# Optimization experiments

Measured on AMD Instinct MI355X. Metric: run time of the kernel, lower is better.

The kernel has to match this reference:

```python
import math
import jax, jax.numpy as jnp
from jax import lax

D_MODEL = 1024
BATCH = 2
SEQ = 8192
DEPTH = 4
DEC_BATCH = 32
DEC_SEQ = 8
PAST_LEN = 8192

N_A_LAYERS = DEPTH // 2
N_B_LAYERS = DEPTH - N_A_LAYERS
EXPAND = 2
D_INNER = EXPAND * D_MODEL
SSM_HEADDIM = 64
SSM_HEADS = D_INNER // SSM_HEADDIM
SSM_GROUPS = 4
D_STATE = 128
CONV_K = 4
CONV_DIM = D_INNER + 2 * SSM_GROUPS * D_STATE
SSD_CHUNK = 128
M_IN_DIM = D_INNER + CONV_DIM + SSM_HEADS
ATT_HEAD_DIM = 64
ATT_HEADS = D_MODEL // ATT_HEAD_DIM
ATT_KV_HEADS = 4
ATT_REP = ATT_HEADS // ATT_KV_HEADS
DILATION_GROUPS = ((128, 1), (512, 4), (2048, 16))
N_DGROUPS = len(DILATION_GROUPS)
ATT_WIDTH = ATT_HEADS * ATT_HEAD_DIM
KV_DIM = 2 * N_DGROUPS * ATT_KV_HEADS * ATT_HEAD_DIM
Q_BLOCK = 128
ROPE_THETA = 10000.0
PLE_DIM = 256
EPS = 1e-6


def rms_norm(x, w):
    xf = x.astype(jnp.float32)
    y = xf * lax.rsqrt(jnp.mean(xf * xf, axis=-1, keepdims=True) + EPS)
    return (y * w.astype(jnp.float32)).astype(x.dtype)


def rope(x, pos):
    half = x.shape[-1] // 2
    inv = 1.0 / (ROPE_THETA ** (jnp.arange(half, dtype=jnp.float32) / half))
    ang = pos.astype(jnp.float32)[:, None] * inv[None, :]
    ang = ang.reshape((ang.shape[0],) + (1,) * (x.ndim - 3) + (half,))
    cos, sin = jnp.cos(ang), jnp.sin(ang)
    xf = x.astype(jnp.float32)
    x1, x2 = xf[..., :half], xf[..., half:]
    return jnp.concatenate([x1 * cos - x2 * sin, x2 * cos + x1 * sin], axis=-1).astype(x.dtype)


def ssd(x, dt, A, B, C, h0, chunk):
    b, L, nh, p = x.shape
    g, n = B.shape[2], B.shape[3]
    r = nh // g
    c = L // chunk
    f32 = jnp.float32
    x = x.astype(f32).reshape(b, c, chunk, g, r, p)
    dt = dt.astype(f32).reshape(b, c, chunk, g, r)
    B = B.astype(f32).reshape(b, c, chunk, g, n)
    C = C.astype(f32).reshape(b, c, chunk, g, n)
    acum = jnp.cumsum(dt * A.reshape(g, r), axis=2)
    causal = jnp.tril(jnp.ones((chunk, chunk), dtype=bool))
    seg = acum[:, :, :, None] - acum[:, :, None, :]
    decay_ls = jnp.exp(jnp.where(causal[None, None, :, :, None, None], seg, -jnp.inf))
    xdt = x * dt[..., None]
    cb = jnp.einsum('bclgn,bcsgn->bclsg', C, B)
    y_diag = jnp.einsum('bclsgr,bcsgrp->bclgrp', cb[..., None] * decay_ls, xdt)
    decay_end = jnp.exp(acum[:, :, -1:] - acum)
    states = jnp.einsum('bcsgn,bcsgrp->bcgrpn', B, xdt * decay_end[..., None])
    chunk_decay = jnp.exp(acum[:, :, -1])

    def step(h, inp):
        dec, st = inp
        return h * dec[..., None, None] + st, h

    h_final, h_in = lax.scan(step, h0.astype(f32).reshape(b, g, r, p, n),
                             (jnp.moveaxis(chunk_decay, 1, 0), jnp.moveaxis(states, 1, 0)))
    y_off = jnp.einsum('bclgn,cbgrpn->bclgrp', C, h_in) * jnp.exp(acum)[..., None]
    y = (y_diag + y_off).reshape(b, L, nh, p)
    return y, h_final.reshape(b, nh, p, n)


def mamba_mixer(u, conv_state, ssm_state, in_w, conv_w, conv_b, dt_bias, A_log, d_skip, norm_w, out_w):
    b, L, _ = u.shape
    proj = u @ in_w
    z = proj[..., :D_INNER]
    xbc = proj[..., D_INNER:D_INNER + CONV_DIM]
    dt_raw = proj[..., D_INNER + CONV_DIM:]
    xpad = jnp.concatenate([conv_state.astype(xbc.dtype), xbc], axis=1)
    new_conv = xpad[:, xpad.shape[1] - (CONV_K - 1):]
    acc = conv_b + xpad[:, 0:L] * conv_w[0]
    for k in range(1, CONV_K):
        acc = acc + xpad[:, k:k + L] * conv_w[k]
    xbc = jax.nn.silu(acc)
    xs = xbc[..., :D_INNER]
    Bm = xbc[..., D_INNER:D_INNER + SSM_GROUPS * D_STATE].reshape(b, L, SSM_GROUPS, D_STATE)
    Cm = xbc[..., D_INNER + SSM_GROUPS * D_STATE:].reshape(b, L, SSM_GROUPS, D_STATE)
    dt = jax.nn.softplus((dt_raw + dt_bias).astype(jnp.float32))
    A = -jnp.exp(A_log.astype(jnp.float32))
    xh = xs.reshape(b, L, SSM_HEADS, SSM_HEADDIM)
    y, h = ssd(xh, dt, A, Bm, Cm, ssm_state, math.gcd(L, SSD_CHUNK))
    y = y + xh.astype(jnp.float32) * d_skip.astype(jnp.float32)[:, None]
    y = y.reshape(b, L, D_INNER) * jax.nn.silu(z.astype(jnp.float32))
    yg = y.reshape(b, L, SSM_GROUPS, D_INNER // SSM_GROUPS)
    yg = yg * lax.rsqrt(jnp.mean(yg * yg, axis=-1, keepdims=True) + EPS)
    y = yg.reshape(b, L, D_INNER) * norm_w.astype(jnp.float32)
    return y.astype(u.dtype) @ out_w, new_conv, h.astype(ssm_state.dtype)


def shared_kv(h, pos, kv_norm_w, kv_w, k_norm_w):
    b, L, _ = h.shape
    kv = (rms_norm(h, kv_norm_w) @ kv_w).reshape(b, L, 2, N_DGROUPS, ATT_KV_HEADS, ATT_HEAD_DIM)
    k = rope(rms_norm(kv[:, :, 0], k_norm_w), pos)
    return k, kv[:, :, 1]


def dilated_attend(q, kv_groups, rows_groups):
    b, Lq = q.shape[:2]
    outs, lses = [], []
    for gi in range(N_DGROUPS):
        window, dil = DILATION_GROUPS[gi]
        k, v = kv_groups[gi]
        n_keys = window // dil + 1
        idx = rows_groups[gi][:, None] - dil * jnp.arange(n_keys, dtype=jnp.int32)[None, :]
        valid = idx >= 0
        idx = jnp.maximum(idx, 0)
        kg = jnp.take(k, idx, axis=1)
        vg = jnp.take(v, idx, axis=1)
        qg = q[:, :, gi].reshape(b, Lq, ATT_KV_HEADS, ATT_REP, ATT_HEAD_DIM)
        s = jnp.einsum('bqkrd,bqjkd->bqkrj', qg, kg).astype(jnp.float32)
        s = jnp.where(valid[None, :, None, None, :], s, -jnp.inf)
        lse = jax.nn.logsumexp(s, axis=-1)
        pr = jnp.exp(s - lse[..., None])
        o = jnp.einsum('bqkrj,bqjkd->bqkrd', pr.astype(vg.dtype), vg)
        outs.append(o.astype(jnp.float32))
        lses.append(lse)
    wts = jax.nn.softmax(jnp.stack(lses, axis=0), axis=0)
    o = jnp.sum(jnp.stack(outs, axis=0) * wts[..., None], axis=0)
    return o.reshape(b, Lq, ATT_HEADS, ATT_HEAD_DIM)


def prompt_attend(q, k, v):
    b, L = q.shape[:2]
    nb = L // Q_BLOCK
    kvs = [(k[:, :, g], v[:, :, g]) for g in range(N_DGROUPS)]
    qb = jnp.moveaxis(q.reshape((b, nb, Q_BLOCK) + q.shape[2:]), 1, 0)
    starts = jnp.arange(nb, dtype=jnp.int32) * Q_BLOCK

    def blk(args):
        qi, st = args
        rows = st + jnp.arange(Q_BLOCK, dtype=jnp.int32)
        return dilated_attend(qi, kvs, [rows] * N_DGROUPS)

    o = lax.map(blk, (qb, starts))
    return jnp.moveaxis(o, 0, 1).reshape(b, L, ATT_HEADS, ATT_HEAD_DIM)


def attn_mixer(u, pos, attend, in_w, q_norm_w, out_w):
    b, L, _ = u.shape
    proj = u @ in_w
    q = proj[..., :N_DGROUPS * ATT_WIDTH].reshape(b, L, N_DGROUPS, ATT_HEADS, ATT_HEAD_DIM)
    gate = proj[..., N_DGROUPS * ATT_WIDTH:]
    q = rope(rms_norm(q, q_norm_w), pos) * (ATT_HEAD_DIM ** -0.5)
    o = attend(q)
    y = o.reshape(b, L, ATT_WIDTH) * jax.nn.silu(gate.astype(jnp.float32))
    return y.astype(u.dtype) @ out_w


def ple_add(h, p_i, ple_w_i, gate_w_i, ple_norm_i):
    gate = jax.nn.sigmoid((rms_norm(h, ple_norm_i) @ gate_w_i).astype(jnp.float32))
    return h + (gate * (p_i @ ple_w_i).astype(jnp.float32)).astype(h.dtype)


def trunk(x, p, pos, conv_states, ssm_states, make_attend, W):
    h = x
    new_conv, new_ssm = [], []
    k_sh, v_sh, attend = None, None, None
    for i in range(DEPTH):
        if i < N_A_LAYERS:
            u = rms_norm(h, W['norm_w'][i])
            out, c_new, s_new = mamba_mixer(u, conv_states[i], ssm_states[i], W['m_in_w'][i], W['m_conv_w'][i],
                                            W['m_conv_b'][i], W['m_dt_bias'][i], W['m_A_log'][i], W['m_D'][i],
                                            W['m_norm_w'][i], W['m_out_w'][i])
            new_conv.append(c_new)
            new_ssm.append(s_new)
        else:
            if i == N_A_LAYERS:
                k_sh, v_sh = shared_kv(h, pos, W['kv_norm_w'], W['kv_w'], W['k_norm_w'])
                attend = make_attend(k_sh, v_sh)
            j = i - N_A_LAYERS
            u = rms_norm(h, W['norm_w'][i])
            out = attn_mixer(u, pos, attend, W['a_in_w'][j], W['a_q_norm_w'][j], W['a_out_w'][j])
        h = h + out
        h = ple_add(h, p[i], W['ple_w'][i], W['ple_gate_w'][i], W['ple_norm_w'][i])
    return h, jnp.stack(new_conv, axis=0), jnp.stack(new_ssm, axis=0), k_sh, v_sh


def setup_inputs(seed: int = 0) -> dict:
    key = jax.random.key(seed)
    ks = jax.random.split(key, 32)
    f32 = jnp.float32

    def nrm(k, shape):
        return jax.random.normal(k, shape, f32)

    dt0 = jnp.exp(jax.random.uniform(ks[0], (N_A_LAYERS, SSM_HEADS), f32) * (math.log(0.1) - math.log(0.001)) + math.log(0.001))
    dt_bias = dt0 + jnp.log(-jnp.expm1(-dt0))
    A_log = jnp.log(jax.random.uniform(ks[1], (N_A_LAYERS, SSM_HEADS), f32, 1.0, 16.0))
    win_len = [min(w, PAST_LEN) for (w, _) in DILATION_GROUPS]
    return {
        'x_prompt': nrm(ks[2], (BATCH, SEQ, D_MODEL)),
        'x_sample': nrm(ks[3], (DEC_BATCH, DEC_SEQ, D_MODEL)),
        'state_ssm': 0.1 * nrm(ks[4], (N_A_LAYERS, DEC_BATCH, SSM_HEADS, SSM_HEADDIM, D_STATE)),
        'state_conv': nrm(ks[5], (N_A_LAYERS, DEC_BATCH, CONV_K - 1, CONV_DIM)),
        'cache_kv_g1': nrm(ks[6], (DEC_BATCH, win_len[0], 2, ATT_KV_HEADS, ATT_HEAD_DIM)),
        'cache_kv_g2': nrm(ks[7], (DEC_BATCH, win_len[1], 2, ATT_KV_HEADS, ATT_HEAD_DIM)),
        'cache_kv_g3': nrm(ks[8], (DEC_BATCH, win_len[2], 2, ATT_KV_HEADS, ATT_HEAD_DIM)),
        'p_prompt': nrm(ks[9], (DEPTH, BATCH, SEQ, PLE_DIM)),
        'p_sample': nrm(ks[10], (DEPTH, DEC_BATCH, DEC_SEQ, PLE_DIM)),
        'norm_w': 1.0 + 0.02 * nrm(ks[11], (DEPTH, D_MODEL)),
        'm_in_w': nrm(ks[12], (N_A_LAYERS, D_MODEL, M_IN_DIM)) * D_MODEL ** -0.5,
        'm_conv_w': nrm(ks[13], (N_A_LAYERS, CONV_K, CONV_DIM)) * CONV_K ** -0.5,
        'm_conv_b': 0.02 * nrm(ks[14], (N_A_LAYERS, CONV_DIM)),
        'm_dt_bias': dt_bias,
        'm_A_log': A_log,
# ... rest of the reference not shown
```

## Files before the change

### kernel.hip

```cpp
#include <hip/hip_runtime.h>
#include <cstdio>
#include <cstdint>

#define LAS __attribute__((address_space(3)))
#define RLX_AGENT __ATOMIC_RELAXED, __HIP_MEMORY_SCOPE_AGENT
typedef unsigned short bf16;
typedef float f32x4 __attribute__((ext_vector_type(4)));
typedef float f32x2 __attribute__((ext_vector_type(2)));
typedef unsigned u32x4 __attribute__((ext_vector_type(4)));
typedef unsigned u32x2 __attribute__((ext_vector_type(2)));
typedef short bf16x8 __attribute__((ext_vector_type(8)));
typedef __bf16 bf16x2_t __attribute__((ext_vector_type(2)));

__device__ __forceinline__ unsigned pk2(float lo, float hi) { f32x2 v = {lo, hi}; bf16x2_t b = __builtin_convertvector(v, bf16x2_t); return __builtin_bit_cast(unsigned, b); }
__device__ __forceinline__ float bflo(unsigned u) { return __uint_as_float(u << 16); }
__device__ __forceinline__ float bfhi(unsigned u) { return __uint_as_float(u & 0xffff0000u); }
__device__ __forceinline__ float bf1(bf16 h) { return __uint_as_float(((unsigned)h) << 16); }
__device__ __forceinline__ void unpack8(const u32x4 v, float* f) { f[0] = bflo(v.x); f[1] = bfhi(v.x); f[2] = bflo(v.y); f[3] = bfhi(v.y); f[4] = bflo(v.z); f[5] = bfhi(v.z); f[6] = bflo(v.w); f[7] = bfhi(v.w); }
__device__ __forceinline__ u32x4 pack8(const float* f) { u32x4 v; v.x = pk2(f[0], f[1]); v.y = pk2(f[2], f[3]); v.z = pk2(f[4], f[5]); v.w = pk2(f[6], f[7]); return v; }
__device__ __forceinline__ float silu_f(float x) { return x / (1.f + __expf(-x)); }
__device__ __forceinline__ float sigmoid_f(float x) { return 1.f / (1.f + __expf(-x)); }
__device__ __forceinline__ float softplus_f(float x) { return x > 20.f ? x : log1pf(__expf(x)); }
__device__ __forceinline__ float wave_sum(float v) {
#pragma unroll
// ... 233 lines not shown
constexpr size_t WS_DTRAW = 152 * MiB, WS_DTC = 155 * MiB, WS_ACU = 157 * MiB, WS_XSS = 159 * MiB, WS_YSRAW = 162 * MiB;
constexpr size_t WS_ZB = 164 * MiB, WS_XBC = 229 * MiB, WS_XT = 327 * MiB, WS_BROW = 391 * MiB, WS_BT = 407 * MiB, WS_CROW = 423 * MiB, WS_STATES = 439 * MiB;
constexpr size_t WS_YB = WS_XBC;
constexpr size_t WS_GATE = WS_ZB, WS_Q = WS_XBC, WS_KVRAW = WS_XT, WS_KN = WS_BROW, WS_KSS = WS_CROW, WS_VSS = WS_CROW + 1 * MiB, WS_VT = WS_STATES, WS_OB = WS_STATES + 24 * MiB;
constexpr size_t WS_END = 503 * MiB;
constexpr int CW_BAR = 4096;
constexpr int ROPE_ROWS = 8200;

constexpr int RING_BYTES = 151552, MISC_OFF = RING_BYTES + 320, LDS_BYTES = 155648;

struct Args { const float* in[27]; float* out; unsigned char* ws; unsigned long long dup; int ph_lo, ph_hi; };

struct Ctx {
    LAS unsigned char* lds;
    int tid, lane, wave, vcu, G;
    int gw, ngw;
    const float* const* in; float* out; unsigned char* ws;
};

template <int C1, int C2, int C3, int LD0, int LD1, int LD2, bool HAS_DT>
struct EpiSplit {
    static constexpr bool PERM = true, AFTER_DRAIN = false;
    const float* ssq; bf16* p0; bf16* p1; bf16* p2; float* dt;
    template <int LD> __device__ __forceinline__ void seg(const f32x4 (&acc)[2][2][4][2], bf16* base, unsigned row0, unsigned col0) const {
#pragma unroll
        for (int ai = 0; ai < 2; ++ai)
#pragma unroll
            for (int m = 0; m < 4; ++m) { const unsigned r = row0 + ai * 128 + m * 16; bf16* rowp = base + (r * (unsigned)LD + col0); const float s = rsqrtf(ssq[r] * (1.f / 1024.f) + EPS);
#pragma unroll
                for (int bj = 0; bj < 2; ++bj) { const f32x4 v0 = acc[ai][bj][m][0] * s, v1 = acc[ai][bj][m][1] * s;
                    u32x4 w; w.x = pk2(v0[0], v0[1]); w.y = pk2(v0[2], v0[3]); w.z = pk2(v1[0], v1[1]); w.w = pk2(v1[2], v1[3]);
                    *(u32x4*)(rowp + bj * 128) = w; } }
    }
    __device__ __forceinline__ void operator()(const f32x4 (&acc)[2][2][4][2], const pg8::Unit& u, int wr, int wc, int fr, int fq) const {
        const int colt = u.pn * 256; const unsigned row0 = u.pm * 256 + wr * 64 + fr; const unsigned cw = wc * 32 + 8 * fq;
        if (colt >= C3) {
            if (HAS_DT && wc == 0) {
#pragma unroll
                for (int ai = 0; ai < 2; ++ai)
#pragma unroll
                    for (int m = 0; m < 4; ++m) { const unsigned r = row0 + ai * 128 + m * 16; float* o = dt + (r * 32u + 8 * fq); const float s = rsqrtf(ssq[r] * (1.f / 1024.f) + EPS);
                        *(f32x4*)o = acc[ai][0][m][0] * s; *(f32x4*)(o + 4) = acc[ai][0][m][1] * s; }
            }
            return;
        }
        if (colt < C1) seg<LD0>(acc, p0, row0, colt + cw);
        else if (colt < C2) seg<LD1>(acc, p1, row0, colt - C1 + cw);
        else seg<LD2>(acc, p2, row0, colt - C2 + cw);
    }
};

template <int MODE> struct EpiRes {
    static constexpr bool PERM = true, AFTER_DRAIN = false;
    float* H; bf16* HB; float* ssq_out; const float* ssq_in; const bf16* PP; float* Hout;
    __device__ __forceinline__ void operator()(const f32x4 (&acc)[2][2][4][2], const pg8::Unit& u, int wr, int wc, int fr, int fq) const {
        const int row0 = u.pm * 256 + wr * 64 + fr, col0 = u.pn * 256 + wc * 32 + 8 * fq;
#pragma unroll
        for (int ai = 0; ai < 2; ++ai)
#pragma unroll
            for (int m = 0; m < 4; ++m) {
                const int r = row0 + ai * 128 + m * 16; const size_t off = (size_t)r * DM + col0;
                float rs = 1.f; if (MODE == 1) rs = rsqrtf(ssq_in[r] * (1.f / 1024.f) + EPS);
                float ss = 0.f;
#pragma unroll
                for (int bj = 0; bj < 2; ++bj) {
                    const f32x4 b0 = *(const f32x4*)(H + off + bj * 128), b1 = *(const f32x4*)(H + off + bj * 128 + 4);
                    f32x4 d0 = acc[ai][bj][m][0], d1 = acc[ai][bj][m][1];
                    if (MODE == 1) {
                        const u32x4 pv = *(const u32x4*)(PP + off + bj * 128); float pf[8]; unpack8(pv, pf);
#pragma unroll
                        for (int j = 0; j < 4; ++j) { d0[j] = sigmoid_f(d0[j] * rs) * pf[j]; d1[j] = sigmoid_f(d1[j] * rs) * pf[4 + j]; }
                    }
                    const f32x4 h0 = b0 + d0, h1 = b1 + d1;
                    *(f32x4*)(Hout + off + bj * 128) = h0; *(f32x4*)(Hout + off + bj * 128 + 4) = h1;
                    u32x4 w; w.x = pk2(h0[0], h0[1]); w.y = pk2(h0[2], h0[3]); w.z = pk2(h1[0], h1[1]); w.w = pk2(h1[2], h1[3]);
                    *(u32x4*)(HB + off + bj * 128) = w;
                    ss += (h0[0] * h0[0] + h0[1] * h0[1]) + (h0[2] * h0[2] + h0[3] * h0[3]) + (h1[0] * h1[0] + h1[1] * h1[1]) + (h1[2] * h1[2] + h1[3] * h1[3]);
                }
                ss += __shfl_xor(ss, 16); ss += __shfl_xor(ss, 32);
                if (fq == 0 && ssq_out != nullptr) atomicAdd(ssq_out + r, ss);
                if (m & 1) asm volatile("" ::: "memory");
            }
    }
};

struct EpiPlain {
    static constexpr bool PERM = true, AFTER_DRAIN = false;
    bf16* O; int ld;
    __device__ __forceinline__ void operator()(const f32x4 (&acc)[2][2][4][2], const pg8::Unit& u, int wr, int wc, int fr, int fq) const {
        const int row0 = u.pm * 256 + wr * 64 + fr, col0 = u.pn * 256 + wc * 32 + 8 * fq;
#pragma unroll
        for (int ai = 0; ai < 2; ++ai)
#pragma unroll
            for (int m = 0; m < 4; ++m) { bf16* rowp = O + (size_t)(row0 + ai * 128 + m * 16) * ld + col0;
#pragma unroll
                for (int bj = 0; bj < 2; ++bj) { const f32x4 v0 = acc[ai][bj][m][0], v1 = acc[ai][bj][m][1];
                    u32x4 w; w.x = pk2(v0[0], v0[1]); w.y = pk2(v0[2], v0[3]); w.z = pk2(v1[0], v1[1]); w.w = pk2(v1[2], v1[3]);
                    *(u32x4*)(rowp + bj * 128) = w; } }
    }
};

__device__ __forceinline__ void transpose_item(const float* __restrict__ W, int K, int Nsrc, bf16* __restrict__ WT, int row_off, const float* __restrict__ scale,
                                               LAS float* scr, int kb, int nb, int lane) {
    const int k0 = 64 * kb, n0 = 64 * nb;
    const int c = lane & 7, ns = lane >> 3;
    if (n0 >= Nsrc) {
#pragma unroll
        for (int j = 0; j < 8; ++j) { const int n = ns + 8 * j; *(u32x4*)(WT + (size_t)(row_off + n0 + n) * K + k0 + 8 * c) = (u32x4){0u, 0u, 0u, 0u}; }
        return;
    }
    const int r4 = lane >> 4, c16 = lane & 15;
    f32x4 v[16];
#pragma unroll
    for (int i = 0; i < 16; ++i) { v[i] = (f32x4){0.f, 0.f, 0.f, 0.f}; if (n0 + 4 * c16 < Nsrc) v[i] = *(const f32x4*)(W + (size_t)(k0 + 4 * i + r4) * Nsrc + n0 + 4 * c16); }
#pragma unroll
    for (int i = 0; i < 16; ++i) { const int kk = 4 * i + r4; const float sc = scale ? scale[k0 + kk] : 1.f; LAS float* d = scr + kk * 65 + 4 * c16;
        d[0] = v[i][0] * sc; d[1] = v[i][1] * sc; d[2] = v[i][2] * sc; d[3] = v[i][3] * sc; }
    asm volatile("s_waitcnt lgkmcnt(0)" ::: "memory");
#pragma unroll
    for (int j = 0; j < 8; ++j) { const int n = ns + 8 * j; const LAS float* s = scr + (8 * c) * 65 + n;
        u32x4 o; o.x = pk2(s[0 * 65], s[1 * 65]); o.y = pk2(s[2 * 65], s[3 * 65]); o.z = pk2(s[4 * 65], s[5 * 65]); o.w = pk2(s[6 * 65], s[7 * 65]);
        *(u32x4*)(WT + (size_t)(row_off + n0 + n) * K + k0 + 8 * c) = o; }
    asm volatile("s_waitcnt lgkmcnt(0)" ::: "memory");
}

struct WJob { const float* W; const float* scale; bf16* WT; int K, Nsrc, Ndst, row_off; };

__device__ __forceinline__ void p0_prologue(const Ctx& C) {
    LAS float* scr = (LAS float*)(C.lds + C.wave * 17408);
    unsigned char* ws = C.ws;
#pragma unroll 1
    for (int job = 0; job < 20; ++job) {
        WJob J;
        if (job < 2)       { J = {C.in[10] + (size_t)job * 1024 * MINW, C.in[9] + job * 1024, (bf16*)(ws + (job ? WS_WIN1 : WS_WIN0)), 1024, MINW, MINP, 0}; }
        else if (job < 4)  { const int i = job - 2; J = {C.in[17] + (size_t)i * 2048 * 1024, C.in[16] + i * 2048, (bf16*)(ws + (i ? WS_WOUT1 : WS_WOUT0)), 2048, 1024, 1024, 0}; }
        else if (job == 4) { J = {C.in[19], C.in[18], (bf16*)(ws + WS_WKVA), 1024, 1536, 1536, 0}; }
        else if (job == 5) { J = {C.in[21], C.in[9] + 2 * 1024, (bf16*)(ws + WS_WKVA), 1024, 4096, 4096, 1536}; }
        else if (job == 6) { J = {C.in[21] + (size_t)1024 * 4096, C.in[9] + 3 * 1024, (bf16*)(ws + WS_WAIN1), 1024, 4096, 4096, 0}; }
        else if (job < 9)  { const int i = job - 7; J = {C.in[23] + (size_t)i * 1024 * 1024, nullptr, (bf16*)(ws + (i ? WS_WAOUT1 : WS_WAOUT0)), 1024, 1024, 1024, 0}; }
        else if (job < 13) { const int i = job - 9; J = {C.in[25] + (size_t)i * 1024 * 1024, C.in[26] + i * 1024, (bf16*)(ws + WS_WG0 + (size_t)i * 2 * MiB), 1024, 1024, 1024, 0}; }
        else if (job < 17) { const int i = job - 13; J = {C.in[24] + (size_t)i * 256 * 1024, nullptr, (bf16*)(ws + WS_WP0 + (size_t)i * 512 * 1024), 256, 1024, 1024, 0}; }
        else break;
        const int nblk = J.Ndst / 64, nitems = (J.K / 64) * nblk;
        for (int it = C.gw; it < nitems; it += C.ngw) transpose_item(J.W, J.K, J.Nsrc, J.WT, J.row_off, J.scale, scr, it / nblk, it % nblk, C.lane);
    }
    {
        float* H = C.out; bf16* HB = (bf16*)(ws + WS_OB); float* ssq = (float*)(ws + WS_SSQ);
        for (int m = C.gw; m < TT; m += C.ngw) {
            const float* xrow = (m < TP) ? C.in[0] + (size_t)m * DM : C.in[1] + (size_t)(m - TP) * DM;
            const f32x4* xr = (const f32x4*)xrow + C.lane;
            f32x4 v[4]; float s = 0.f;
#pragma unroll
            for (int j = 0; j < 4; ++j) { v[j] = xr[64 * j]; s += (v[j][0] * v[j][0] + v[j][1] * v[j][1]) + (v[j][2] * v[j][2] + v[j][3] * v[j][3]); }
            s = wave_sum(s);
            f32x4* ho = (f32x4*)(H + (size_t)m * DM) + C.lane; u32x2* bo = (u32x2*)(HB + (size_t)m * DM) + C.lane;
#pragma unroll
            for (int j = 0; j < 4; ++j) { ho[64 * j] = v[j]; u32x2 w; w.x = pk2(v[j][0], v[j][1]); w.y = pk2(v[j][2], v[j][3]); bo[64 * j] = w; }
            if (C.lane == 0) ssq[m] = s;
        }
    }
    {
        float* rc = (float*)(ws + WS_ROPEC); float* rsn = (float*)(ws + WS_ROPES);
        const int gt = C.gw * 64 + C.lane, ngt = C.ngw * 64;
        for (int e = gt; e < ROPE_ROWS * 32; e += ngt) {
            const int pos = e >> 5, i = e & 31;
            const float inv = 1.0f / powf(10000.0f, (float)i / 32.0f);
            const float ang = (float)pos * inv;
            rc[e] = cosf(ang); rsn[e] = sinf(ang);
        }
    }
}

__device__ __forceinline__ void convert_p(const Ctx& C, int layer, bf16* dst) {
    const float* pp = C.in[7] + (size_t)layer * TP * 256; const float* ps = C.in[8] + (size_t)layer * TSM * 256;
    const int gt = C.gw * 64 + C.lane, ngt = C.ngw * 64;
    for (int e = gt; e < TT * 32; e += ngt) {
        const int row = e >> 5, c = (e & 31) * 8;
        const float* src = (row < TP) ? pp + (size_t)row * 256 + c : ps + (size_t)(row - TP) * 256 + c;
        const f32x4 a = *(const f32x4*)src, b = *(const f32x4*)(src + 4);
        u32x4 w; w.x = pk2(a[0], a[1]); w.y = pk2(a[2], a[3]); w.z = pk2(b[0], b[1]); w.w = pk2(b[2], b[3]);
        *(u32x4*)(dst + (size_t)row * 256 + c) = w;
    }
}

__device__ __forceinline__ void p2_conv(const Ctx& C, int layer) {
    unsigned char* ws = C.ws;
    const bf16* XBC = (const bf16*)(ws + WS_XBC);
    bf16* XT = (bf16*)(ws + WS_XT); bf16* BROW = (bf16*)(ws + WS_BROW); bf16* BT = (bf16*)(ws + WS_BT); bf16* CROW = (bf16*)(ws + WS_CROW);
    const float* cw = C.in[11] + (size_t)layer * 4 * CONVD; const float* cbias = C.in[12] + (size_t)layer * CONVD;
    for (int unit = blockIdx.x; unit < 128 * 12; unit += C.G) {
        const int cidx = unit / 12, cb = unit % 12;
        const int c8 = cb * 32 + (C.tid >> 4), run = C.tid & 15, ch = c8 * 8;
        const int tok0 = cidx * 128 + run * 8, sseq0 = (cidx & 63) * 128 + run * 8;
        float w[4][8], o[8][8];
#pragma unroll
        for (int k = 0; k < 4; ++k) { const f32x4 a = *(const f32x4*)(cw + k * CONVD + ch), b = *(const f32x4*)(cw + k * CONVD + ch + 4);
#pragma unroll
            for (int i = 0; i < 4; ++i) { w[k][i] = a[i]; w[k][4 + i] = b[i]; } }
        { const f32x4 a = *(const f32x4*)(cbias + ch), b = *(const f32x4*)(cbias + ch + 4);
#pragma unroll
            for (int j = 0; j < 8; ++j)
#pragma unroll
                for (int i = 0; i < 4; ++i) { o[j][i] = a[i]; o[j][4 + i] = b[i]; } }
        u32x4 raw[11];
#pragma unroll
        for (int r = 0; r < 11; ++r) { raw[r] = (u32x4){0u, 0u, 0u, 0u}; if (sseq0 + r - 3 >= 0) raw[r] = *(const u32x4*)(XBC + (size_t)(tok0 + r - 3) * CONVD + ch); }
#pragma unroll
        for (int r = 0; r < 11; ++r) { float x[8]; unpack8(raw[r], x);
#pragma unroll
            for (int j = 0; j < 8; ++j) { const int k = r - j; if (k >= 0 && k < 4) {
// ... 312 lines not shown
            for (int pt = 0; pt < 4; ++pt) acc[lt][pt] *= e; }
#pragma unroll 1
        for (int ks = 0; ks < 2 * half + 2; ++ks) {
            const int s0 = ks * 32 + 8 * fq;
            bf16x8 xf[4];
#pragma unroll
            for (int pt = 0; pt < 4; ++pt) xf[pt] = *(const bf16x8*)(xt + (size_t)(pt * 16 + fr) * 128 + s0);
            float ds[8], as[8];
            { const f32x4 d0 = *(LAS f32x4*)(dtl + s0), d1 = *(LAS f32x4*)(dtl + s0 + 4), a0 = *(LAS f32x4*)(acl + s0), a1 = *(LAS f32x4*)(acl + s0 + 4);
#pragma unroll
              for (int j = 0; j < 4; ++j) { ds[j] = d0[j]; ds[4 + j] = d1[j]; as[j] = a0[j]; as[4 + j] = a1[j]; } }
#pragma unroll
            for (int lt = 0; lt < 4; ++lt) if (4 * half + lt >= 2 * ks) {
                const int l = (4 * half + lt) * 16 + fr;
                const u32x4 raw = *(LAS u32x4*)(CBs + l * S3_LD + s0);
                float gv[8]; unpack8(raw, gv);
#pragma unroll
                for (int j = 0; j < 8; ++j) { const int s = s0 + j; float v = gv[j] * __expf(al[lt] - as[j]) * ds[j]; v = (s <= l) ? v : 0.f; gv[j] = (s == l) ? v + Dh : v; }
                const bf16x8 gf = __builtin_bit_cast(bf16x8, pack8(gv));
#pragma unroll
                for (int pt = 0; pt < 4; ++pt) acc[lt][pt] = MFMA16(xf[pt], gf, acc[lt][pt]);
            }
        }
#pragma unroll
        for (int lt = 0; lt < 4; ++lt)
#pragma unroll
            for (int pt = 0; pt < 4; ++pt) { u32x2 v; v.x = pk2(acc[lt][pt][0], acc[lt][pt][1]); v.y = pk2(acc[lt][pt][2], acc[lt][pt][3]);
                *(LAS u32x2*)(Ys + (lt * 16 + fr) * S3_YLD + w * 64 + pt * 16 + 4 * fq) = v; }
        __syncthreads();
        {
            const int lr = tid >> 3, oc = tid & 7; const size_t tok = (size_t)cidx * 128 + half * 64 + lr;
            const bf16* zrow = (const bf16*)(ws + WS_ZB) + tok * DIN + g * 512 + oc * 64;
            bf16* yrow = (bf16*)(ws + WS_YB) + tok * DIN + g * 512 + oc * 64;
            float v[8][8]; float ss = 0.f;
#pragma unroll
            for (int c = 0; c < 8; ++c) { const u32x4 yr = *(LAS u32x4*)(Ys + lr * S3_YLD + oc * 64 + c * 8); const u32x4 zr = *(const u32x4*)(zrow + c * 8);
                float zf[8]; unpack8(yr, v[c]); unpack8(zr, zf);
#pragma unroll
                for (int j = 0; j < 8; ++j) { v[c][j] *= silu_f(zf[j]); ss += v[c][j] * v[c][j]; } }
            ss += __shfl_xor(ss, 1); ss += __shfl_xor(ss, 2); ss += __shfl_xor(ss, 4);
            const float rs = rsqrtf(ss * (1.f / 512.f) + EPS);
#pragma unroll
            for (int c = 0; c < 8; ++c) {
#pragma unroll
                for (int j = 0; j < 8; ++j) v[c][j] *= rs;
                *(u32x4*)(yrow + c * 8) = pack8(v[c]); }
        }
        __syncthreads();
    }
}

template <int MODE>
__device__ __forceinline__ void side_gemm(const Ctx& C, const bf16* __restrict__ A, const bf16* __restrict__ Wt, int K,
                                          float* H, float* Hout, bf16* HB, float* ssq_out, const float* ssq_in, const bf16* PP, bf16* OUT) {
    const int lane = C.lane, w = C.wave, fr = lane & 15, fq = lane >> 4, tid = C.tid;
    LAS float* red = (LAS float*)C.lds;
    const int kper = K >> 3;
    for (int tile = C.vcu; tile < 256; tile += C.G) {
        const int rg = tile >> 4, cg = tile & 15;
        const bf16* ap = A + (size_t)(TP + rg * 16 + fr) * K + w * kper + 8 * fq;
        const bf16* wp = Wt + (size_t)(cg * 64 + fr) * K + w * kper + 8 * fq;
        f32x4 acc[4];
#pragma unroll
        for (int ct = 0; ct < 4; ++ct) acc[ct] = (f32x4){0.f, 0.f, 0.f, 0.f};
#pragma unroll 1
        for (int k0 = 0; k0 < kper; k0 += 128) {
            bf16x8 af[4], wf[4][4];
#pragma unroll
            for (int s = 0; s < 4; ++s) if (k0 + 32 * s < kper) {
                af[s] = *(const bf16x8*)(ap + k0 + 32 * s);
#pragma unroll
                for (int ct = 0; ct < 4; ++ct) wf[s][ct] = *(const bf16x8*)(wp + (size_t)ct * 16 * K + k0 + 32 * s);
            }
#pragma unroll
            for (int s = 0; s < 4; ++s) if (k0 + 32 * s < kper) {
#pragma unroll
                for (int ct = 0; ct < 4; ++ct) acc[ct] = MFMA16(wf[s][ct], af[s], acc[ct]);
            }
        }
#pragma unroll
        for (int ct = 0; ct < 4; ++ct) *(LAS f32x4*)(red + (w * 16 + fr) * 64 + ct * 16 + 4 * fq) = acc[ct];
        __syncthreads();
        if (tid < 256) {
            const int m = tid >> 4, c4 = (tid & 15) * 4;
            f32x4 v = (f32x4){0.f, 0.f, 0.f, 0.f};
#pragma unroll
            for (int ww = 0; ww < 8; ++ww) v += *(LAS f32x4*)(red + (ww * 16 + m) * 64 + c4);
            const int row = TP + rg * 16 + m; const size_t off = (size_t)row * DM + cg * 64 + c4;
            if (MODE == 2) {
                u32x2 o; o.x = pk2(v[0], v[1]); o.y = pk2(v[2], v[3]); *(u32x2*)(OUT + off) = o;
            } else {
                if (MODE == 1) {
                    const float rs = rsqrtf(ssq_in[row] * (1.f / 1024.f) + EPS);
                    const u32x2 pr = *(const u32x2*)(PP + off);
                    v[0] = sigmoid_f(v[0] * rs) * bflo(pr.x); v[1] = sigmoid_f(v[1] * rs) * bfhi(pr.x); v[2] = sigmoid_f(v[2] * rs) * bflo(pr.y); v[3] = sigmoid_f(v[3] * rs) * bfhi(pr.y);
                }
                const f32x4 h = *(const f32x4*)(H + off) + v;
                *(f32x4*)(Hout + off) = h;
                u32x2 o; o.x = pk2(h[0], h[1]); o.y = pk2(h[2], h[3]); *(u32x2*)(HB + off) = o;
                float ss = (h[0] * h[0] + h[1] * h[1]) + (h[2] * h[2] + h[3] * h[3]);
                ss += __shfl_xor(ss, 1); ss += __shfl_xor(ss, 2); ss += __shfl_xor(ss, 4); ss += __shfl_xor(ss, 8);
                if ((tid & 15) == 0 && ssq_out != nullptr) atomicAdd(ssq_out + row, ss);
            }
        }
        __syncthreads();
    }
}

__device__ __forceinline__ void p9_kvpass(const Ctx& C) {
    unsigned char* ws = C.ws;
    const bf16* KVRAW = (const bf16*)(ws + WS_KVRAW); bf16* KN = (bf16*)(ws + WS_KN); bf16* VT = (bf16*)(ws + WS_VT);
    float* KSS = (float*)(ws + WS_KSS); float* VSS = (float*)(ws + WS_VSS);
    const float* ropec = (const float*)(ws + WS_ROPEC); const float* ropes = (const float*)(ws + WS_ROPES);
    const float* knw = C.in[20];
    const int lane = C.lane, q4 = lane & 3;
    float wk[16];
#pragma unroll
    for (int j = 0; j < 8; ++j) { wk[j] = knw[8 * q4 + j]; wk[8 + j] = knw[32 + 8 * q4 + j]; }
    for (int pass = C.gw; pass < TT * 12 / 16; pass += C.ngw) {
        const int hr = pass * 16 + (lane >> 2), row = hr / 12, gk = hr % 12, gi = gk >> 2, kh = gk & 3;
        const bf16* src = KVRAW + (size_t)row * 1536 + gk * 64 + 8 * q4;
        float k[16], v[16];
        unpack8(*(const u32x4*)src, k); unpack8(*(const u32x4*)(src + 32), k + 8);
        unpack8(*(const u32x4*)(src + 768), v); unpack8(*(const u32x4*)(src + 768 + 32), v + 8);
        float ss = 0.f;
#pragma unroll
        for (int j = 0; j < 16; ++j) ss += k[j] * k[j];
        ss += __shfl_xor(ss, 1); ss += __shfl_xor(ss, 2);
        const float rs = rsqrtf(ss * (1.f / 64.f) + EPS);
        const int pos = (row < TP) ? (row & 8191) : 8192 + ((row - TP) & 7);
        float ko[16];
#pragma unroll
        for (int j = 0; j < 8; ++j) { const float x1 = k[j] * rs * wk[j], x2 = k[8 + j] * rs * wk[8 + j];
            const float c = ropec[pos * 32 + 8 * q4 + j], s = ropes[pos * 32 + 8 * q4 + j];
            ko[j] = x1 * c - x2 * s; ko[8 + j] = x2 * c + x1 * s; }
        bf16* kd = KN + (size_t)row * 768 + gk * 64 + 8 * q4;
        *(u32x4*)kd = pack8(ko); *(u32x4*)(kd + 32) = pack8(ko + 8);
        float* ok = nullptr; float* ov = nullptr;
        if (row < TP) {
            const int b = row >> 13, W = (gi == 0) ? 128 : (gi == 1) ? 512 : 2048;
            const size_t obase = (gi == 0) ? O_KVP1 : (gi == 1) ? O_KVP2 : O_KVP3;
            if (pos >= 8192 - W) { const int jw = pos - (8192 - W); ok = C.out + obase + ((size_t)(b * W + jw) * 2) * 256 + kh * 64 + 8 * q4; ov = ok + 256; }
        } else {
            const int rs_ = row - TP;
            const size_t obase = (gi == 0) ? O_KVS1 : (gi == 1) ? O_KVS2 : O_KVS3;
            ok = C.out + obase + ((size_t)rs_ * 2) * 256 + kh * 64 + 8 * q4; ov = ok + 256;
            float* k2 = KSS + (size_t)rs_ * 768 + gk * 64 + 8 * q4; float* v2 = VSS + (size_t)rs_ * 768 + gk * 64 + 8 * q4;
#pragma unroll
            for (int h2 = 0; h2 < 2; ++h2) {
                *(f32x4*)(k2 + 32 * h2) = (f32x4){ko[8 * h2], ko[8 * h2 + 1], ko[8 * h2 + 2], ko[8 * h2 + 3]}; *(f32x4*)(k2 + 32 * h2 + 4) = (f32x4){ko[8 * h2 + 4], ko[8 * h2 + 5], ko[8 * h2 + 6], ko[8 * h2 + 7]};
                *(f32x4*)(v2 + 32 * h2) = (f32x4){v[8 * h2], v[8 * h2 + 1], v[8 * h2 + 2], v[8 * h2 + 3]}; *(f32x4*)(v2 + 32 * h2 + 4) = (f32x4){v[8 * h2 + 4], v[8 * h2 + 5], v[8 * h2 + 6], v[8 * h2 + 7]}; }
        }
// ... 270 lines not shown
    {
        f32x4 mine = o[0]; float li = linv[0];
#pragma unroll
        for (int rep = 1; rep < 4; ++rep) if (kq == rep) { mine = o[rep]; li = linv[rep]; }
        const size_t off = (size_t)row * 1024 + (kh * 4 + kq) * 64 + 4 * c16;
        const u32x2 gr = *(const u32x2*)(GATE + off);
        u32x2 w; w.x = pk2(mine[0] * li * silu_f(bflo(gr.x)), mine[1] * li * silu_f(bfhi(gr.x))); w.y = pk2(mine[2] * li * silu_f(bflo(gr.y)), mine[3] * li * silu_f(bfhi(gr.y)));
        *(u32x2*)(OB + off) = w;
    }
    asm volatile("s_waitcnt lgkmcnt(0)" ::: "memory");
}

constexpr int N_PHASES = 35;
#ifndef PH_MASK
#define PH_MASK 0xFFFFFFu
#endif
#define PHK(k) (((PH_MASK) >> (k)) & 1u)
#ifndef DUP_MASK
#define DUP_MASK 0ull
#endif
#ifndef MK_LAUNCH_PER_PHASE
#define MK_LAUNCH_PER_PHASE 0
#endif

__device__ __forceinline__ Ctx make_ctx(const Args& args, LAS unsigned char* lds) {
    Ctx C; int t = threadIdx.x; asm volatile("" : "+v"(t));
    int bx = blockIdx.x, G = gridDim.x; asm volatile("" : "+s"(bx), "+s"(G));
    C.lds = lds; C.tid = t; C.lane = t & 63; C.wave = __builtin_amdgcn_readfirstlane(t >> 6);
    C.G = G; C.vcu = (G % 8 == 0) ? (bx % 8) * (G / 8) + bx / 8 : bx;
    C.gw = C.vcu * 8 + C.wave; C.ngw = G * 8;
    C.in = args.in; C.out = args.out; C.ws = args.ws;
    return C;
}
template <class Epi> __device__ __forceinline__ void run_gemm(const Ctx& C, const bf16* A, const bf16* Bt, int N, int K, const Epi& E, int M = TT) {
    asm volatile("" : "+s"(K), "+s"(N), "+s"(M));
    pg8::Gemm g{A, Bt, M, N, K}; pg8::StaticOrder S; S.init(M, N, C.G, (int)blockIdx.x);
    pg8::gemm_phase<Epi, pg8::StaticOrder, true, true>(C.lds, g, S, E);
}

__global__ void __launch_bounds__(512, 2) mk_fwd(Args args) {
    extern __shared__ __attribute__((aligned(16))) unsigned char lds_raw[];
    LAS unsigned char* const ldsb = (LAS unsigned char*)lds_raw;
    for (int u = threadIdx.x; u < (LDS_BYTES - RING_BYTES) / 4; u += 512) ((LAS unsigned*)(ldsb + RING_BYTES))[u] = 0u;
    __syncthreads();
    const int lo = args.ph_lo, hi = args.ph_hi;
    if (hi - lo > 1) (void)xcd_barrier_post((unsigned*)(args.ws + WS_CTL) + CW_BAR, (volatile LAS unsigned*)(ldsb + MISC_OFF) + 8);
    for (int ph = lo; ph < hi; ++ph) {
        bool need_bar = true;
        const int nrep = 1 + (int)((args.dup >> ph) & 1ull);
#pragma unroll 1
        for (int rep = 0; rep < nrep; ++rep) {
        const Ctx C = make_ctx(args, ldsb);
        unsigned char* ws = C.ws;
        float* H = C.out; float* SSQ = (float*)(ws + WS_SSQ);
        bf16* HB0 = (bf16*)(ws + WS_HB); bf16* HB1 = (bf16*)(ws + WS_OB);
        bf16* PBUF[2] = {(bf16*)(ws + WS_PBUFA), (bf16*)(ws + WS_PBUFB)};
        bf16* PP = (bf16*)(ws + WS_PP);
        float* Hw = rep ? (float*)(ws + WS_ZB) : H; bf16* HB0w = rep ? (bf16*)(ws + WS_XT) : HB0; bf16* HB1w = rep ? (bf16*)(ws + WS_XT) : HB1; float* SSQd = SSQ + (size_t)8 * TT;
        if (ph == 0) { if (PHK(0)) {
            const Ctx& Cp = C; p0_prologue(Cp);
            convert_p(Cp, 0, PBUF[0]);  }
        } else if (ph < 19) {
            const int i = (ph - 1) / 9, sub = (ph - 1) % 9;
            if (sub == 0) { if (PHK(1)) {
                EpiSplit<2048, 5120, 5120, 2048, 3072, 3072, true> E{SSQ + (size_t)(2 * i) * TT, (bf16*)(ws + WS_ZB), (bf16*)(ws + WS_XBC), nullptr, (float*)(ws + WS_DTRAW)};
                run_gemm(C, HB1, (const bf16*)(ws + (i ? WS_WIN1 : WS_WIN0)), MINP, 1024, E);  }
            } else if (sub == 1) { if (PHK(2)) {
                const Ctx& Cp = C; p2_conv(Cp, i);
                convert_p(Cp, i + 1, PBUF[(i + 1) & 1]);  }
            } else if (sub == 2) { need_bar = false; if (PHK(3)) {
                const Ctx& Cp = C; LAS float* wl = (LAS float*)(Cp.lds + Cp.wave * 16384);
                for (int task = Cp.gw; task < 1024; task += Cp.ngw) ssd_sample_task(Cp, i, task >> 5, task & 31, wl);  }
            } else if (sub == 3) { if (PHK(14)) {
                const Ctx& Cp = C; for (int task = Cp.ngw - 1 - Cp.gw; task < 4096; task += Cp.ngw) s1_task(Cp, task >> 5, task & 31);  }
            } else if (sub == 4) { if (PHK(4)) {
                const Ctx& Cp = C; s2_scan(Cp, i, rep);
                sample_norm(Cp);  }
            } else if (sub == 5) { if (PHK(5)) {
                const Ctx& Cp = C; for (int unit = Cp.vcu; unit < 512; unit += Cp.G) s3_unit(Cp, i, unit >> 2, unit & 3);  }
            } else if (sub == 6) { need_bar = false; if (PHK(6)) {
                EpiRes<0> E{H, HB0w, rep ? SSQd : SSQ + (size_t)(2 * i + 1) * TT, nullptr, nullptr, Hw};
                run_gemm(C, (const bf16*)(ws + WS_YB), (const bf16*)(ws + (i ? WS_WOUT1 : WS_WOUT0)), 1024, 2048, E, TP);
                side_gemm<0>(C, (const bf16*)(ws + WS_YB), (const bf16*)(ws + (i ? WS_WOUT1 : WS_WOUT0)), 2048, H, Hw, HB0w, E.ssq_out, nullptr, nullptr, nullptr); }
            } else if (sub == 7) { if (PHK(15)) {
                EpiPlain E2{PP, 1024};
                run_gemm(C, PBUF[i & 1], (const bf16*)(ws + WS_WP0 + (size_t)i * 512 * 1024), 1024, 256, E2, TP);
                side_gemm<2>(C, PBUF[i & 1], (const bf16*)(ws + WS_WP0 + (size_t)i * 512 * 1024), 256, nullptr, nullptr, nullptr, nullptr, nullptr, nullptr, PP); }
            } else { if (PHK(7)) {
                EpiRes<1> E{H, HB1w, rep ? SSQd : SSQ + (size_t)(2 * i + 2) * TT, SSQ + (size_t)(2 * i + 1) * TT, PP, Hw};
                run_gemm(C, HB0, (const bf16*)(ws + WS_WG0 + (size_t)i * 2 * MiB), 1024, 1024, E, TP);
                side_gemm<1>(C, HB0, (const bf16*)(ws + WS_WG0 + (size_t)i * 2 * MiB), 1024, H, Hw, HB1w, E.ssq_out, E.ssq_in, PP, nullptr); }
            }
        } else {
            const int j = (ph - 19) / 8, sub = (ph - 19) % 8, l = 2 + j;
            if (sub == 0) {
                if (j == 0) { if (PHK(8)) {
                    EpiSplit<1536, 4608, 5632, 1536, 3072, 1024, false> E{SSQ + (size_t)4 * TT, (bf16*)(ws + WS_KVRAW), (bf16*)(ws + WS_Q), (bf16*)(ws + WS_GATE), nullptr};
                    run_gemm(C, HB1, (const bf16*)(ws + WS_WKVA), 5632, 1024, E);  }
                } else { if (PHK(9)) {
                    EpiSplit<3072, 4096, 4096, 3072, 1024, 1024, false> E{SSQ + (size_t)6 * TT, (bf16*)(ws + WS_Q), (bf16*)(ws + WS_GATE), nullptr, nullptr};
                    run_gemm(C, HB1, (const bf16*)(ws + WS_WAIN1), 4096, 1024, E);  }
                }
            } else if (sub == 1) {
                if (j == 0) { if (PHK(10)) { const Ctx& Cp = C; p9_kvpass(Cp); convert_p(Cp, 3, PBUF[1]);  } } else need_bar = false;
            } else if (sub == 2) { need_bar = false; if (PHK(11)) {
                const Ctx& Cp = C; LAS float* wl = (LAS float*)(Cp.lds + Cp.wave * 16384);
                for (int task = Cp.gw; task < 1024; task += Cp.ngw) attn_sample_task(Cp, j, task, wl);  }
            } else if (sub == 3) { if (PHK(16)) {
                const Ctx& Cp = C; attn_band_phase<1>(Cp, j, (unsigned)(args.dup >> 60) & 7u); }
            } else if (sub == 4) { if (PHK(17)) {
                const Ctx& Cp = C; attn_band_phase<0>(Cp, j, (unsigned)(args.dup >> 60) & 7u); }
            } else if (sub == 5) { need_bar = false; if (PHK(12)) {
                EpiRes<0> E{H, HB0w, rep ? SSQd : SSQ + (size_t)(2 * l + 1) * TT, nullptr, nullptr, Hw};
                run_gemm(C, (const bf16*)(ws + WS_OB), (const bf16*)(ws + (j ? WS_WAOUT1 : WS_WAOUT0)), 1024, 1024, E, TP);
                side_gemm<0>(C, (const bf16*)(ws + WS_OB), (const bf16*)(ws + (j ? WS_WAOUT1 : WS_WAOUT0)), 1024, H, Hw, HB0w, E.ssq_out, nullptr, nullptr, nullptr); }
            } else if (sub == 6) { if (PHK(15)) {
                EpiPlain E2{PP, 1024};
                run_gemm(C, PBUF[l & 1], (const bf16*)(ws + WS_WP0 + (size_t)l * 512 * 1024), 1024, 256, E2, TP);
                side_gemm<2>(C, PBUF[l & 1], (const bf16*)(ws + WS_WP0 + (size_t)l * 512 * 1024), 256, nullptr, nullptr, nullptr, nullptr, nullptr, nullptr, PP); }
            } else { if (PHK(13)) {
                EpiRes<1> E{H, HB1w, rep ? SSQd : ((l < 3) ? SSQ + (size_t)(2 * l + 2) * TT : nullptr), SSQ + (size_t)(2 * l + 1) * TT, PP, Hw};
                run_gemm(C, HB0, (const bf16*)(ws + WS_WG0 + (size_t)l * 2 * MiB), 1024, 1024, E, TP);
                side_gemm<1>(C, HB0, (const bf16*)(ws + WS_WG0 + (size_t)l * 2 * MiB), 1024, H, Hw, HB1w, E.ssq_out, E.ssq_in, PP, nullptr); }
            }
        }
        }
        if (ph + 1 < hi && need_bar) { XcdBarrier bar; bar.bar = (unsigned*)(args.ws + WS_CTL) + CW_BAR; bar.x = xb_xcc_id(); bar.st = (volatile LAS unsigned*)(ldsb + MISC_OFF) + 8; xcd_barrier(bar); if (args.dup >> 63) xcd_barrier(bar); }
    }
}

extern "C" void kernel_launch(void* const* d_in, const int* in_sizes, int n_in, void* d_out, int out_size, void* d_ws, size_t ws_size, hipStream_t stream) {
    static int grid = 0;
    if (grid == 0) {
        int dev = 0, cus = 0;
        if (n_in != 27 || ws_size < WS_END) { fprintf(stderr, "kernel_launch: unexpected n_in %d or ws_size %zu\n", n_in, ws_size); grid = -1; return; }
        if (hipGetDevice(&dev) != hipSuccess || hipDeviceGetAttribute(&cus, hipDeviceAttributeMultiprocessorCount, dev) != hipSuccess) { grid = -1; return; }
        if (hipFuncSetAttribute((const void*)mk_fwd, hipFuncAttributeMaxDynamicSharedMemorySize, LDS_BYTES) != hipSuccess) { grid = -1; return; }
        grid = cus;
    }
    if (grid < 0) return;
    (void)hipMemsetAsync((char*)d_ws + WS_CTL, 0, WS_ZERO_BYTES, stream);
    Args a{};
    for (int i = 0; i < 27; ++i) a.in[i] = (const float*)d_in[i];
    a.out = (float*)d_out; a.ws = (unsigned char*)d_ws; a.dup = (unsigned long long)(DUP_MASK);
#if MK_LAUNCH_PER_PHASE
    for (int ph = 0; ph < N_PHASES; ++ph) { a.ph_lo = ph; a.ph_hi = ph + 1; hipLaunchKernelGGL(mk_fwd, dim3(grid), dim3(512), LDS_BYTES, stream, a); }
#else
    a.ph_lo = 0; a.ph_hi = N_PHASES;
    hipLaunchKernelGGL(mk_fwd, dim3(grid), dim3(512), LDS_BYTES, stream, a);
#endif
}
```

Baseline: 2.654 ms.

## Carry residual stream in bf16 instead of fp32 between layers

```diff
diff --git a/kernel.hip b/kernel.hip
--- a/kernel.hip
+++ b/kernel.hip
@@ -309,7 +309,7 @@
 
 template <int MODE> struct EpiRes {
     static constexpr bool PERM = true, AFTER_DRAIN = false;
-    float* H; bf16* HB; float* ssq_out; const float* ssq_in; const bf16* PP; float* Hout;
+    const bf16* Hin; bf16* Hout; float* ssq_out; const float* ssq_in; const bf16* PP; float* Yf32;
     __device__ __forceinline__ void operator()(const f32x4 (&acc)[2][2][4][2], const pg8::Unit& u, int wr, int wc, int fr, int fq) const {
         const int row0 = u.pm * 256 + wr * 64 + fr, col0 = u.pn * 256 + wc * 32 + 8 * fq;
 #pragma unroll
@@ -321,17 +321,17 @@
                 float ss = 0.f;
 #pragma unroll
                 for (int bj = 0; bj < 2; ++bj) {
-                    const f32x4 b0 = *(const f32x4*)(H + off + bj * 128), b1 = *(const f32x4*)(H + off + bj * 128 + 4);
+                    float hb[8]; unpack8(*(const u32x4*)(Hin + off + bj * 128), hb);
                     f32x4 d0 = acc[ai][bj][m][0], d1 = acc[ai][bj][m][1];
                     if (MODE == 1) {
                         const u32x4 pv = *(const u32x4*)(PP + off + bj * 128); float pf[8]; unpack8(pv, pf);
 #pragma unroll
                         for (int j = 0; j < 4; ++j) { d0[j] = sigmoid_f(d0[j] * rs) * pf[j]; d1[j] = sigmoid_f(d1[j] * rs) * pf[4 + j]; }
                     }
-                    const f32x4 h0 = b0 + d0, h1 = b1 + d1;
-                    *(f32x4*)(Hout + off + bj * 128) = h0; *(f32x4*)(Hout + off + bj * 128 + 4) = h1;
+                    const f32x4 h0 = (f32x4){hb[0], hb[1], hb[2], hb[3]} + d0, h1 = (f32x4){hb[4], hb[5], hb[6], hb[7]} + d1;
+                    if (Yf32 != nullptr) { *(f32x4*)(Yf32 + off + bj * 128) = h0; *(f32x4*)(Yf32 + off + bj * 128 + 4) = h1; }
                     u32x4 w; w.x = pk2(h0[0], h0[1]); w.y = pk2(h0[2], h0[3]); w.z = pk2(h1[0], h1[1]); w.w = pk2(h1[2], h1[3]);
-                    *(u32x4*)(HB + off + bj * 128) = w;
+                    if (Hout != nullptr) *(u32x4*)(Hout + off + bj * 128) = w;
                     ss += (h0[0] * h0[0] + h0[1] * h0[1]) + (h0[2] * h0[2] + h0[3] * h0[3]) + (h1[0] * h1[0] + h1[1] * h1[1]) + (h1[2] * h1[2] + h1[3] * h1[3]);
                 }
                 ss += __shfl_xor(ss, 16); ss += __shfl_xor(ss, 32);
@@ -402,7 +402,7 @@
         for (int it = C.gw; it < nitems; it += C.ngw) transpose_item(J.W, J.K, J.Nsrc, J.WT, J.row_off, J.scale, scr, it / nblk, it % nblk, C.lane);
     }
     {
-        float* H = C.out; bf16* HB = (bf16*)(ws + WS_OB); float* ssq = (float*)(ws + WS_SSQ);
+        bf16* HB = (bf16*)C.out; float* ssq = (float*)(ws + WS_SSQ);
         for (int m = C.gw; m < TT; m += C.ngw) {
             const float* xrow = (m < TP) ? C.in[0] + (size_t)m * DM : C.in[1] + (size_t)(m - TP) * DM;
             const f32x4* xr = (const f32x4*)xrow + C.lane;
@@ -410,9 +410,9 @@
 #pragma unroll
             for (int j = 0; j < 4; ++j) { v[j] = xr[64 * j]; s += (v[j][0] * v[j][0] + v[j][1] * v[j][1]) + (v[j][2] * v[j][2] + v[j][3] * v[j][3]); }
             s = wave_sum(s);
-            f32x4* ho = (f32x4*)(H + (size_t)m * DM) + C.lane; u32x2* bo = (u32x2*)(HB + (size_t)m * DM) + C.lane;
-#pragma unroll
-            for (int j = 0; j < 4; ++j) { ho[64 * j] = v[j]; u32x2 w; w.x = pk2(v[j][0], v[j][1]); w.y = pk2(v[j][2], v[j][3]); bo[64 * j] = w; }
+            u32x2* bo = (u32x2*)(HB + (size_t)m * DM) + C.lane;
+#pragma unroll
+            for (int j = 0; j < 4; ++j) { u32x2 w; w.x = pk2(v[j][0], v[j][1]); w.y = pk2(v[j][2], v[j][3]); bo[64 * j] = w; }
             if (C.lane == 0) ssq[m] = s;
         }
     }
@@ -831,7 +831,7 @@
 
 template <int MODE>
 __device__ __forceinline__ void side_gemm(const Ctx& C, const bf16* __restrict__ A, const bf16* __restrict__ Wt, int K,
-                                          float* H, float* Hout, bf16* HB, float* ssq_out, const float* ssq_in, const bf16* PP, bf16* OUT) {
+                                          const bf16* Hin, bf16* Hout, float* Yf32, float* ssq_out, const float* ssq_in, const bf16* PP, bf16* OUT) {
     const int lane = C.lane, w = C.wave, fr = lane & 15, fq = lane >> 4, tid = C.tid;
     LAS float* red = (LAS float*)C.lds;
     const int kper = K >> 3;
@@ -874,9 +874,10 @@
                     const u32x2 pr = *(const u32x2*)(PP + off);
                     v[0] = sigmoid_f(v[0] * rs) * bflo(pr.x); v[1] = sigmoid_f(v[1] * rs) * bfhi(pr.x); v[2] = sigmoid_f(v[2] * rs) * bflo(pr.y); v[3] = sigmoid_f(v[3] * rs) * bfhi(pr.y);
                 }
-                const f32x4 h = *(const f32x4*)(H + off) + v;
-                *(f32x4*)(Hout + off) = h;
-                u32x2 o; o.x = pk2(h[0], h[1]); o.y = pk2(h[2], h[3]); *(u32x2*)(HB + off) = o;
+                const u32x2 hr = *(const u32x2*)(Hin + off);
+                const f32x4 h = (f32x4){bflo(hr.x), bfhi(hr.x), bflo(hr.y), bfhi(hr.y)} + v;
+                if (Yf32 != nullptr) *(f32x4*)(Yf32 + off) = h;
+                if (Hout != nullptr) { u32x2 o; o.x = pk2(h[0], h[1]); o.y = pk2(h[2], h[3]); *(u32x2*)(Hout + off) = o; }
                 float ss = (h[0] * h[0] + h[1] * h[1]) + (h[2] * h[2] + h[3] * h[3]);
                 ss += __shfl_xor(ss, 1); ss += __shfl_xor(ss, 2); ss += __shfl_xor(ss, 4); ss += __shfl_xor(ss, 8);
                 if ((tid & 15) == 0 && ssq_out != nullptr) atomicAdd(ssq_out + row, ss);
@@ -1253,11 +1254,12 @@
         for (int rep = 0; rep < nrep; ++rep) {
         const Ctx C = make_ctx(args, ldsb);
         unsigned char* ws = C.ws;
-        float* H = C.out; float* SSQ = (float*)(ws + WS_SSQ);
-        bf16* HB0 = (bf16*)(ws + WS_HB); bf16* HB1 = (bf16*)(ws + WS_OB);
+        float* SSQ = (float*)(ws + WS_SSQ);
+        bf16* HB0 = (bf16*)(ws + WS_HB); bf16* HB1 = (bf16*)C.out;
         bf16* PBUF[2] = {(bf16*)(ws + WS_PBUFA), (bf16*)(ws + WS_PBUFB)};
         bf16* PP = (bf16*)(ws + WS_PP);
-        float* Hw = rep ? (float*)(ws + WS_ZB) : H; bf16* HB0w = rep ? (bf16*)(ws + WS_XT) : HB0; bf16* HB1w = rep ? (bf16*)(ws + WS_XT) : HB1; float* SSQd = SSQ + (size_t)8 * TT;
+        bf16* HB0w = rep ? (bf16*)(ws + WS_XT) : HB0; bf16* HB1w = rep ? (bf16*)(ws + WS_XT) : HB1; float* SSQd = SSQ + (size_t)8 * TT;
+        float* Yfin = rep ? (float*)(ws + WS_ZB) : C.out;
         if (ph == 0) { if (PHK(0)) {
             const Ctx& Cp = C; p0_prologue(Cp);
             convert_p(Cp, 0, PBUF[0]);  }
@@ -1280,17 +1282,17 @@
             } else if (sub == 5) { if (PHK(5)) {
                 const Ctx& Cp = C; for (int unit = Cp.vcu; unit < 512; unit += Cp.G) s3_unit(Cp, i, unit >> 2, unit & 3);  }
             } else if (sub == 6) { need_bar = false; if (PHK(6)) {
-                EpiRes<0> E{H, HB0w, rep ? SSQd : SSQ + (size_t)(2 * i + 1) * TT, nullptr, nullptr, Hw};
+                EpiRes<0> E{HB1, HB0w, rep ? SSQd : SSQ + (size_t)(2 * i + 1) * TT, nullptr, nullptr, nullptr};
                 run_gemm(C, (const bf16*)(ws + WS_YB), (const bf16*)(ws + (i ? WS_WOUT1 : WS_WOUT0)), 1024, 2048, E, TP);
-                side_gemm<0>(C, (const bf16*)(ws + WS_YB), (const bf16*)(ws + (i ? WS_WOUT1 : WS_WOUT0)), 2048, H, Hw, HB0w, E.ssq_out, nullptr, nullptr, nullptr); }
+                side_gemm<0>(C, (const bf16*)(ws + WS_YB), (const bf16*)(ws + (i ? WS_WOUT1 : WS_WOUT0)), 2048, HB1, HB0w, nullptr, E.ssq_out, nullptr, nullptr, nullptr); }
             } else if (sub == 7) { if (PHK(15)) {
                 EpiPlain E2{PP, 1024};
                 run_gemm(C, PBUF[i & 1], (const bf16*)(ws + WS_WP0 + (size_t)i * 512 * 1024), 1024, 256, E2, TP);
                 side_gemm<2>(C, PBUF[i & 1], (const bf16*)(ws + WS_WP0 + (size_t)i * 512 * 1024), 256, nullptr, nullptr, nullptr, nullptr, nullptr, nullptr, PP); }
             } else { if (PHK(7)) {
-                EpiRes<1> E{H, HB1w, rep ? SSQd : SSQ + (size_t)(2 * i + 2) * TT, SSQ + (size_t)(2 * i + 1) * TT, PP, Hw};
+                EpiRes<1> E{HB0, HB1w, rep ? SSQd : SSQ + (size_t)(2 * i + 2) * TT, SSQ + (size_t)(2 * i + 1) * TT, PP, nullptr};
                 run_gemm(C, HB0, (const bf16*)(ws + WS_WG0 + (size_t)i * 2 * MiB), 1024, 1024, E, TP);
-                side_gemm<1>(C, HB0, (const bf16*)(ws + WS_WG0 + (size_t)i * 2 * MiB), 1024, H, Hw, HB1w, E.ssq_out, E.ssq_in, PP, nullptr); }
+                side_gemm<1>(C, HB0, (const bf16*)(ws + WS_WG0 + (size_t)i * 2 * MiB), 1024, HB0, HB1w, nullptr, E.ssq_out, E.ssq_in, PP, nullptr); }
             }
         } else {
             const int j = (ph - 19) / 8, sub = (ph - 19) % 8, l = 2 + j;
@@ -1312,17 +1314,17 @@
             } else if (sub == 4) { if (PHK(17)) {
                 const Ctx& Cp = C; attn_band_phase<0>(Cp, j, (unsigned)(args.dup >> 60) & 7u); }
             } else if (sub == 5) { need_bar = false; if (PHK(12)) {
-                EpiRes<0> E{H, HB0w, rep ? SSQd : SSQ + (size_t)(2 * l + 1) * TT, nullptr, nullptr, Hw};
+                EpiRes<0> E{HB1, HB0w, rep ? SSQd : SSQ + (size_t)(2 * l + 1) * TT, nullptr, nullptr, nullptr};
                 run_gemm(C, (const bf16*)(ws + WS_OB), (const bf16*)(ws + (j ? WS_WAOUT1 : WS_WAOUT0)), 1024, 1024, E, TP);
-                side_gemm<0>(C, (const bf16*)(ws + WS_OB), (const bf16*)(ws + (j ? WS_WAOUT1 : WS_WAOUT0)), 1024, H, Hw, HB0w, E.ssq_out, nullptr, nullptr, nullptr); }
+                side_gemm<0>(C, (const bf16*)(ws + WS_OB), (const bf16*)(ws + (j ? WS_WAOUT1 : WS_WAOUT0)), 1024, HB1, HB0w, nullptr, E.ssq_out, nullptr, nullptr, nullptr); }
             } else if (sub == 6) { if (PHK(15)) {
                 EpiPlain E2{PP, 1024};
                 run_gemm(C, PBUF[l & 1], (const bf16*)(ws + WS_WP0 + (size_t)l * 512 * 1024), 1024, 256, E2, TP);
                 side_gemm<2>(C, PBUF[l & 1], (const bf16*)(ws + WS_WP0 + (size_t)l * 512 * 1024), 256, nullptr, nullptr, nullptr, nullptr, nullptr, nullptr, PP); }
             } else { if (PHK(13)) {
-                EpiRes<1> E{H, HB1w, rep ? SSQd : ((l < 3) ? SSQ + (size_t)(2 * l + 2) * TT : nullptr), SSQ + (size_t)(2 * l + 1) * TT, PP, Hw};
+                EpiRes<1> E{HB0, (l == 3 && !rep) ? nullptr : HB1w, rep ? SSQd : ((l < 3) ? SSQ + (size_t)(2 * l + 2) * TT : nullptr), SSQ + (size_t)(2 * l + 1) * TT, PP, (l == 3) ? Yfin : nullptr};
                 run_gemm(C, HB0, (const bf16*)(ws + WS_WG0 + (size_t)l * 2 * MiB), 1024, 1024, E, TP);
-                side_gemm<1>(C, HB0, (const bf16*)(ws + WS_WG0 + (size_t)l * 2 * MiB), 1024, H, Hw, HB1w, E.ssq_out, E.ssq_in, PP, nullptr); }
+                side_gemm<1>(C, HB0, (const bf16*)(ws + WS_WG0 + (size_t)l * 2 * MiB), 1024, HB0, E.Hout, E.Yf32, E.ssq_out, E.ssq_in, PP, nullptr); }
             }
         }
         }
```

After: 2.490 ms. 1.07x faster.
